# Kernel optimization log

Hardware: AMD Instinct MI355X
Metric: run time of the kernel (lower is better)

The kernel has to match this reference:

```python
import jax, jax.numpy as jnp
from jax import lax

D_MODEL = 1024
BATCH = 16
SEQ = 4096
DEPTH = 1
DEC_BATCH = 32
DEC_SEQ = 64
PAST_LEN = 4096

CHUNK = 64
Q_BLOCK = 128
HEAD_DIM = 64
N_HEADS_A = 8
N_KV_A = 2
N_IDX_HEADS = 8
IDX_DIM = 64
TOPK_MAX = 256
N_HEADS_B = 8
MIX_WIDTH = (N_HEADS_A + N_HEADS_B) * HEAD_DIM
ROT_DIM = HEAD_DIM // 4
ROPE_THETA = 500000.0
D_FF = 2816
LN_EPS = 1e-5
ALPHA = (2.0 * DEPTH) ** 0.25
BETA = (8.0 * DEPTH) ** -0.25
COL_SIZES = (N_HEADS_A * HEAD_DIM, N_KV_A * HEAD_DIM, N_KV_A * HEAD_DIM,
             N_IDX_HEADS * IDX_DIM, IDX_DIM, N_IDX_HEADS,
             N_HEADS_B * HEAD_DIM, N_HEADS_B * HEAD_DIM, N_HEADS_B * HEAD_DIM, N_HEADS_B)
N_IN = sum(COL_SIZES)


def layer_norm(x, g, b):
    xf = x.astype(jnp.float32)
    mu = jnp.mean(xf, axis=-1, keepdims=True)
    var = jnp.mean(jnp.square(xf - mu), axis=-1, keepdims=True)
    return ((xf - mu) * lax.rsqrt(var + LN_EPS) * g.astype(jnp.float32) + b.astype(jnp.float32)).astype(x.dtype)


def swiglu(x, w_gate, w_up, w_down):
    return (jax.nn.silu(x @ w_gate) * (x @ w_up)) @ w_down


def macaron_half(x, g, b, w_gate, w_up, w_down):
    return layer_norm(ALPHA * x + 0.5 * swiglu(x, w_gate, w_up, w_down), g, b)


def partial_rope(x, pos):
    half = ROT_DIM // 2
    inv_freq = ROPE_THETA ** (-jnp.arange(half, dtype=jnp.float32) * 2.0 / ROT_DIM)
    ang = pos.astype(jnp.float32)[:, None] * inv_freq[None, :]
    cos = jnp.cos(ang)[None, :, None, :].astype(x.dtype)
    sin = jnp.sin(ang)[None, :, None, :].astype(x.dtype)
    x1 = x[..., :half]
    x2 = x[..., half:ROT_DIM]
    return jnp.concatenate([x1 * cos - x2 * sin, x2 * cos + x1 * sin, x[..., ROT_DIM:]], axis=-1)


def project(h, pos, w_in, b_f):
    B, T = h.shape[0], h.shape[1]
    z = h @ w_in
    parts = []
    off = 0
    for s in COL_SIZES:
        parts.append(z[..., off:off + s])
        off += s
    q_a, k_a, v_a, q_i, k_i, w_i, q_b, k_b, v_b, f_b = parts
    q_a = partial_rope(q_a.reshape(B, T, N_HEADS_A, HEAD_DIM), pos)
    k_a = partial_rope(k_a.reshape(B, T, N_KV_A, HEAD_DIM), pos)
    v_a = v_a.reshape(B, T, N_KV_A, HEAD_DIM)
    q_i = partial_rope(q_i.reshape(B, T, N_IDX_HEADS, IDX_DIM), pos)
    k_i = partial_rope(k_i.reshape(B, T, 1, IDX_DIM), pos)[:, :, 0]
    w_i = w_i * (N_IDX_HEADS ** -0.5)
    q_b = q_b.reshape(B, T, N_HEADS_B, HEAD_DIM)
    k_b = k_b.reshape(B, T, N_HEADS_B, HEAD_DIM)
    v_b = v_b.reshape(B, T, N_HEADS_B, HEAD_DIM)
    logf_b = jax.nn.log_sigmoid((f_b + b_f).astype(jnp.float32))
    return q_a, k_a, v_a, q_i, k_i, w_i, q_b, k_b, v_b, logf_b


def dsa_block(q, qi, wi, qpos, k, v, ki, k_sel):
    B, Tq = q.shape[0], q.shape[1]
    S = k.shape[1]
    rel = jax.nn.relu(jnp.einsum('bthi,bsi->bths', qi, ki) * (IDX_DIM ** -0.5))
    score = jnp.einsum('bth,bths->bts', wi, rel).astype(jnp.float32)
    qchunk = qpos // CHUNK
    admissible = (jnp.arange(S, dtype=jnp.int32) // CHUNK)[None, :] <= qchunk[:, None]
    score = jnp.where(admissible[None], score, -jnp.inf)
    _, idx = lax.top_k(score, k_sel)
    valid = (idx // CHUNK) <= qchunk[None, :, None]
    kg = jax.vmap(lambda kk, ii: kk[ii])(k, idx)
    vg = jax.vmap(lambda vv, ii: vv[ii])(v, idx)
    qg = q.reshape(B, Tq, N_KV_A, N_HEADS_A // N_KV_A, HEAD_DIM)
    logits = jnp.einsum('bthgd,btnhd->bthgn', qg, kg).astype(jnp.float32) * (HEAD_DIM ** -0.5)
    logits = jnp.where(valid[:, :, None, None, :], logits, -jnp.inf)
    p = jax.nn.softmax(logits, axis=-1).astype(v.dtype)
    o = jnp.einsum('bthgn,btnhd->bthgd', p, vg)
    return o.reshape(B, Tq, N_HEADS_A * HEAD_DIM)


def fox_block(q, cq, qpos, k, v, ck_t):
    B, Tq = q.shape[0], q.shape[1]
    S = k.shape[1]
    logits = jnp.einsum('bthd,bshd->bhts', q, k).astype(jnp.float32) * (HEAD_DIM ** -0.5)
    bias = jnp.transpose(cq, (0, 2, 1))[..., :, None] - ck_t[..., None, :]
    causal = jnp.arange(S, dtype=jnp.int32)[None, :] <= qpos[:, None]
    logits = jnp.where(causal, logits + bias, -jnp.inf)
    p = jax.nn.softmax(logits, axis=-1).astype(v.dtype)
    o = jnp.einsum('bhts,bshd->bthd', p, v)
    return o.reshape(B, Tq, N_HEADS_B * HEAD_DIM)


def mixer_prompt(q_a, k_a, v_a, q_i, k_i, w_i, q_b, k_b, v_b, logf_b):
    B, T = q_a.shape[0], q_a.shape[1]
    nb = T // Q_BLOCK
    k_sel = min(TOPK_MAX, T // 4)
    pos = jnp.arange(T, dtype=jnp.int32)
    cum = jnp.cumsum(logf_b, axis=1)
    ck_t = jnp.transpose(cum, (0, 2, 1))

    def blocks(a):
        return jnp.moveaxis(a.reshape((B, nb, Q_BLOCK) + a.shape[2:]), 1, 0)

    def body(xs):
        qa, qi, wi, qb, cq, qpos = xs
        oa = dsa_block(qa, qi, wi, qpos, k_a, v_a, k_i, k_sel)
        ob = fox_block(qb, cq, qpos, k_b, v_b, ck_t)
        return jnp.concatenate([oa, ob], axis=-1)

    out = lax.map(body, (blocks(q_a), blocks(q_i), blocks(w_i), blocks(q_b), blocks(cum),
                         pos.reshape(nb, Q_BLOCK)))
    return jnp.moveaxis(out, 0, 1).reshape(B, T, MIX_WIDTH)


def mixer_sample(q_a, k_a, v_a, q_i, k_i, w_i, q_b, k_b, v_b, logf_b, pos,
                 c_k_a, c_v_a, c_kidx, c_k_b, c_v_b, c_logf):
    past = c_k_a.shape[1]
    ka_all = jnp.concatenate([c_k_a, k_a], axis=1)
    va_all = jnp.concatenate([c_v_a, v_a], axis=1)
    ki_all = jnp.concatenate([c_kidx, k_i], axis=1)
    kb_all = jnp.concatenate([c_k_b, k_b], axis=1)
    vb_all = jnp.concatenate([c_v_b, v_b], axis=1)
    L = ka_all.shape[1]
    k_sel = min(TOPK_MAX, L // 4)
    cum = jnp.cumsum(jnp.concatenate([c_logf.astype(jnp.float32), logf_b], axis=1), axis=1)
    oa = dsa_block(q_a, q_i, w_i, pos, ka_all, va_all, ki_all, k_sel)
    ob = fox_block(q_b, cum[:, past:], pos, kb_all, vb_all, jnp.transpose(cum, (0, 2, 1)))
    return jnp.concatenate([oa, ob], axis=-1)


def setup_inputs(seed: int = 0) -> dict:
    key = jax.random.key(seed)
    ks = jax.random.split(key, 24)
    f32 = jnp.float32
    nrm = lambda k, shape, scale: jax.random.normal(k, shape, f32) * scale
    cache_rows = (DEPTH, DEC_BATCH, PAST_LEN)
    return {
        "x_prompt": nrm(ks[0], (BATCH, SEQ, D_MODEL), 1.0),
        "x_sample": nrm(ks[1], (DEC_BATCH, DEC_SEQ, D_MODEL), 1.0),
        "cache_k_a": nrm(ks[2], cache_rows + (N_KV_A, HEAD_DIM), 1.0),
        "cache_v_a": nrm(ks[3], cache_rows + (N_KV_A, HEAD_DIM), 1.0),
        "cache_kidx_a": nrm(ks[4], cache_rows + (IDX_DIM,), 1.0),
        "cache_k_b": nrm(ks[5], cache_rows + (N_HEADS_B, HEAD_DIM), 1.0),
        "cache_v_b": nrm(ks[6], cache_rows + (N_HEADS_B, HEAD_DIM), 1.0),
        "cache_logf_b": jax.nn.log_sigmoid(jax.random.uniform(ks[7], cache_rows + (N_HEADS_B,), f32, 1.0, 5.0)
                                           + nrm(ks[8], cache_rows + (N_HEADS_B,), 1.0)),
        "w_in": nrm(ks[9], (DEPTH, D_MODEL, N_IN), D_MODEL ** -0.5),
        "b_f": jax.random.uniform(ks[10], (DEPTH, N_HEADS_B), f32, 1.0, 5.0),
        "w_out": nrm(ks[11], (DEPTH, MIX_WIDTH, D_MODEL), BETA * MIX_WIDTH ** -0.5),
        "ln1_g": 1.0 + nrm(ks[12], (DEPTH, D_MODEL), 0.05),
        "ln1_b": nrm(ks[13], (DEPTH, D_MODEL), 0.02),
        "ffn1_w_gate": nrm(ks[14], (DEPTH, D_MODEL, D_FF), D_MODEL ** -0.5),
        "ffn1_w_up": nrm(ks[15], (DEPTH, D_MODEL, D_FF), D_MODEL ** -0.5),
        "ffn1_w_down": nrm(ks[16], (DEPTH, D_FF, D_MODEL), BETA * D_FF ** -0.5),
        "ln2_g": 1.0 + nrm(ks[17], (DEPTH, D_MODEL), 0.05),
        "ln2_b": nrm(ks[18], (DEPTH, D_MODEL), 0.02),
        "ln3_g": 1.0 + nrm(ks[19], (DEPTH, D_MODEL), 0.05),
        "ln3_b": nrm(ks[20], (DEPTH, D_MODEL), 0.02),
        "ffn2_w_gate": nrm(ks[21], (DEPTH, D_MODEL, D_FF), D_MODEL ** -0.5),
        "ffn2_w_up": nrm(ks[22], (DEPTH, D_MODEL, D_FF), D_MODEL ** -0.5),
        "ffn2_w_down": nrm(ks[23], (DEPTH, D_FF, D_MODEL), BETA * D_FF ** -0.5),
    }


def reference(x_prompt, x_sample, cache_k_a, cache_v_a, cache_kidx_a, cache_k_b, cache_v_b, cache_logf_b,
              w_in, b_f, w_out, ln1_g, ln1_b, ffn1_w_gate, ffn1_w_up, ffn1_w_down,
              ln2_g, ln2_b, ln3_g, ln3_b, ffn2_w_gate, ffn2_w_up, ffn2_w_down):
    seq = x_prompt.shape[1]
    dec_seq = x_sample.shape[1]
    past = cache_k_a.shape[2]
    pos_p = jnp.arange(seq, dtype=jnp.int32)
    pos_s = past + jnp.arange(dec_seq, dtype=jnp.int32)
    xp = x_prompt
    xs = x_sample
    rows_p = []
    rows_s = []
    for l in range(DEPTH):
        hp = macaron_half(xp, ln1_g[l], ln1_b[l], ffn1_w_gate[l], ffn1_w_up[l], ffn1_w_down[l])
        qa, ka, va, qi, ki, wi, qb, kb, vb, lfb = project(hp, pos_p, w_in[l], b_f[l])
        mp = mixer_prompt(qa, ka, va, qi, ki, wi, qb, kb, vb, lfb)
        hp = layer_norm(ALPHA * hp + mp @ w_out[l], ln2_g[l], ln2_b[l])
        xp = macaron_half(hp, ln3_g[l], ln3_b[l], ffn2_w_gate[l], ffn2_w_up[l], ffn2_w_down[l])
        rows_p.append((ka, va, ki, kb, vb, lfb))
        hs = macaron_half(xs, ln1_g[l], ln1_b[l], ffn1_w_gate[l], ffn1_w_up[l], ffn1_w_down[l])
        qa, ka, va, qi, ki, wi, qb, kb, vb, lfb = project(hs, pos_s, w_in[l], b_f[l])
        ms = mixer_sample(qa, ka, va, qi, ki, wi, qb, kb, vb, lfb, pos_s,
                          cache_k_a[l], cache_v_a[l], cache_kidx_a[l], cache_k_b[l], cache_v_b[l], cache_logf_b[l])
        hs = layer_norm(ALPHA * hs + ms @ w_out[l], ln2_g[l], ln2_b[l])
        xs = macaron_half(hs, ln3_g[l], ln3_b[l], ffn2_w_gate[l], ffn2_w_up[l], ffn2_w_down[l])
        rows_s.append((ka, va, ki, kb, vb, lfb))
    new_k_a_p, new_v_a_p, new_kidx_p, new_k_b_p, new_v_b_p, new_logf_p = [jnp.stack(a, axis=0) for a in zip(*rows_p)]
    new_k_a_s, new_v_a_s, new_kidx_s, new_k_b_s, new_v_b_s, new_logf_s = [jnp.stack(a, axis=0) for a in zip(*rows_s)]
    y_prompt = xp
    y_sample = xs
    return (y_prompt, y_sample,
            new_k_a_p, new_v_a_p, new_kidx_p, new_k_b_p, new_v_b_p, new_logf_p,
            new_k_a_s, new_v_a_s, new_kidx_s, new_k_b_s, new_v_b_s, new_logf_s)
```

## Files before the change

kernel.hip:

```cpp
#include <hip/hip_runtime.h>
#include <hip/hip_cooperative_groups.h>
#include <cstdio>
#include <cstdint>
namespace cg = cooperative_groups;

constexpr int NP = 65536, NS = 2048, NTOK = NP + NS, DMODEL = 1024, DFF = 2816, NPROJ = 3072;
constexpr float ALPHA_RES = 1.189207115002721f;
constexpr float LNEPS = 1e-5f;
constexpr size_t O_YP = 0, O_YS = 67108864, O_KAP = 69206016, O_VAP = 77594624, O_KIP = 85983232, O_KBP = 90177536, O_VBP = 123731968,
                 O_LFP = 157286400, O_KAS = 157810688, O_VAS = 158072832, O_KIS = 158334976, O_KBS = 158466048, O_VBS = 159514624, O_LFS = 160563200;

namespace pg8 {
#define PG8_LAS __attribute__((address_space(3)))
typedef unsigned short bf16_t;
typedef short bf16x8 __attribute__((ext_vector_type(8)));
typedef float f32x4 __attribute__((ext_vector_type(4)));
typedef unsigned u32x4 __attribute__((ext_vector_type(4)));
constexpr int BM = 256, BK = 64, HALF = 128, HTB = HALF * BK * 2  , STAGE_BYTES = 8 * HTB, NXCD = 8, WGM = 8;

__host__ __device__ __forceinline__ int lds_byte(int r, int c) { const int st = (r >> 4) * 2 + (c >> 5), rr = r & 15, cc = c & 31, ob = rr * 64 + cc * 2; return st * 1024 + (ob ^ (((ob >> 9) & 1) << 5)); }
__host__ __device__ __forceinline__ void stage_rc(int b, int& R, int& C) { const int st = b / 1024, sb = b % 1024, swz = sb ^ (((sb >> 9) & 1) << 5); R = (st >> 1) * 16 + swz / 64; C = (st & 1) * 32 + (swz % 64) / 2; }
__host__ __device__ __forceinline__ int perm32(int rho) { const int n = rho >> 4, i = rho & 15; return 8 * (i >> 2) + 4 * n + (i & 3); }

struct Unit { int pm, pn; };
// ... 210 lines not shown
        if constexpr (ALIGN_EPI) { if (wr == 0) PG8_BAR; }
        if constexpr (!Epi::AFTER_DRAIN) { E(acc, cur, wr, wc, fr, fq); S.done(cur); }
        if (!has_next) break;
#pragma unroll
        for (int a = 0; a < 2; ++a)
#pragma unroll
            for (int b = 0; b < 2; ++b)
#pragma unroll
                for (int m = 0; m < 4; ++m)
#pragma unroll
                    for (int n = 0; n < 2; ++n) acc[a][b][m][n] = (f32x4){0.f, 0.f, 0.f, 0.f};
        cur = nxt; cA = nA; cB = nB; ++ui;
        if constexpr (ALIGN_EPI) { if (wr == 1) PG8_BAR; }
    }
    PG8_WAIT_V(0);
    if constexpr (!ALIGN_EPI) { if (wr == 0) PG8_BAR; }
    PG8_BAR;
    if constexpr (Epi::AFTER_DRAIN) { E.fused(acc, cur, wr, wc, fr, fq, lds, wid, lane); S.done(cur); }
#undef PG8_SA
#undef PG8_SB
#undef PG8_STAGE
#undef PG8_LDA
#undef PG8_LDB
#undef PG8_MMA
#undef PG8_WAIT_V
#undef PG8_WAIT_L
#undef PG8_BAR
#undef PG8_SCHED
}
}

#define LAS __attribute__((address_space(3)))
typedef unsigned short bf16_t;
typedef short bf16x8 __attribute__((ext_vector_type(8)));
typedef short s16x4 __attribute__((ext_vector_type(4)));
typedef float f32x4 __attribute__((ext_vector_type(4)));
typedef float f32x16 __attribute__((ext_vector_type(16)));
typedef unsigned u32x4 __attribute__((ext_vector_type(4)));
typedef unsigned u32x2 __attribute__((ext_vector_type(2)));
typedef LAS const char* lds_cptr;
typedef LAS char* lds_ptr;
using pg8::cvt_pk_bf16;

constexpr size_t MiB = 1u << 20;
constexpr size_t WS_CTL = 0, WS_ROPE = 1 * MiB, WS_W1C = 2 * MiB, WS_W1D = 14 * MiB, WS_W2C = 20 * MiB, WS_W2D = 32 * MiB, WS_WIN = 38 * MiB, WS_WOUT = 44 * MiB,
                 WS_WI = 46 * MiB, WS_CUMP = 51 * MiB, WS_CUMS = 53 * MiB, WS_BMS = 58 * MiB, WS_BMP = 60 * MiB, WS_XB = 92 * MiB, WS_H1B = 224 * MiB, WS_MIX = 356 * MiB,
                 WS_ACT = 488 * MiB, WS_KIC = 860 * MiB, WS_END = 876 * MiB;
constexpr int BMS_W = 66;
constexpr int LDS_BYTES = 147456;

#define BAR_LDS() asm volatile("s_waitcnt lgkmcnt(0)\n\ts_barrier" ::: "memory")
namespace att {
constexpr float C2 = 0.125f * 1.4426950408889634f, LOG2E = 1.4426950408889634f;
constexpr int L_KV = 0, L_CKT = 32768, L_WSF = 33280, L_Q = 35328, L_OST = 36864;
__device__ __forceinline__ int crow(int r, int hi) { return (r & 3) + 8 * (r >> 2) + 4 * hi; }
__device__ __forceinline__ s16x4 vtr(lds_cptr p) { typedef short v4i16_t __attribute__((ext_vector_type(4))); return __builtin_bit_cast(s16x4, __builtin_amdgcn_ds_read_tr16_b64_v4i16((LAS v4i16_t*)p)); }
__device__ __forceinline__ float xhalf_max(float m) { auto rr = __builtin_amdgcn_permlane32_swap(__float_as_uint(m), __float_as_uint(m), false, false); return fmaxf(__uint_as_float(rr[0]), __uint_as_float(rr[1])); }
__device__ __forceinline__ float xhalf_sum(float m) { auto rr = __builtin_amdgcn_permlane32_swap(__float_as_uint(m), __float_as_uint(m), false, false); return __uint_as_float(rr[0]) + __uint_as_float(rr[1]); }
__device__ __forceinline__ void qkt(f32x16& p0, f32x16& p1, lds_cptr Kslot, const bf16x8* qr, int r32, int hi) {
    lds_cptr kb = Kslot + hi * 1024 + r32 * 16;
#pragma unroll
    for (int d0 = 0; d0 < 4; ++d0) {
        const bf16x8 b0 = *(const LAS bf16x8*)(kb + d0 * 2048), b1 = *(const LAS bf16x8*)(kb + d0 * 2048 + 512);
        p0 = __builtin_amdgcn_mfma_f32_32x32x16_bf16(b0, qr[d0], p0, 0, 0, 0); p1 = __builtin_amdgcn_mfma_f32_32x32x16_bf16(b1, qr[d0], p1, 0, 0, 0);
    }
}
__device__ __forceinline__ void pv(f32x16* o, lds_cptr vp, const u32x4* pw) {
#pragma unroll
    for (int d0 = 0; d0 < 2; ++d0)
#pragma unroll
        for (int ks = 0; ks < 4; ++ks) {
            const s16x4 lo = vtr(vp + d0 * 4096 + ks * 1024), hi = vtr(vp + d0 * 4096 + ks * 1024 + 512);
            const bf16x8 b = (bf16x8){lo[0], lo[1], lo[2], lo[3], hi[0], hi[1], hi[2], hi[3]};
            o[d0] = __builtin_amdgcn_mfma_f32_32x32x16_bf16(__builtin_bit_cast(bf16x8, pw[ks]), b, o[d0], 0, 0, 0);
        }
}
struct WaveState { float m, l; f32x16 o[2]; };
__device__ __forceinline__ void ws_init(WaveState& s) { s.m = -INFINITY; s.l = 0.f; s.o[0] = f32x16{}; s.o[1] = f32x16{}; }
__device__ __forceinline__ void softmax_pv(WaveState& s, f32x16& p0, f32x16& p1, lds_cptr Vslot, LAS float* wsf, int lane, int r32, int hi) {
    float ra = fmaxf(p0[0], p1[0]), rb = fmaxf(p0[1], p1[1]);
#pragma unroll
    for (int r = 2; r < 16; r += 2) { ra = fmaxf(fmaxf(ra, p0[r]), p1[r]); rb = fmaxf(fmaxf(rb, p0[r + 1]), p1[r + 1]); }
    const float rm = xhalf_max(fmaxf(ra, rb));
    const bool upd = __any(rm > s.m + 8.0f);
    const float mn = upd ? fmaxf(s.m, rm) : s.m, ms = (mn == -INFINITY) ? 0.f : mn;
    const float alpha = __builtin_amdgcn_exp2f(s.m - ms);
    float sa = 0.f, sb = 0.f;
#pragma unroll
    for (int r = 0; r < 16; ++r) { p0[r] = __builtin_amdgcn_exp2f(p0[r] - ms); p1[r] = __builtin_amdgcn_exp2f(p1[r] - ms); sa += p0[r]; sb += p1[r]; }
    s.l = s.l * alpha + (sa + sb); s.m = mn;
    if (upd) {
        if (hi == 0) wsf[r32] = alpha;
#pragma unroll
        for (int j = 0; j < 4; ++j) { const f32x4 a = *(const LAS f32x4*)(wsf + 8 * j + 4 * hi);
#pragma unroll
            for (int i = 0; i < 4; ++i) { s.o[0][4 * j + i] *= a[i]; s.o[1][4 * j + i] *= a[i]; } }
    }
    u32x4 pw[4];
#pragma unroll
    for (int k = 0; k < 2; ++k) {
        pw[k]     = (u32x4){cvt_pk_bf16(p0[8 * k], p0[8 * k + 1]), cvt_pk_bf16(p0[8 * k + 2], p0[8 * k + 3]), cvt_pk_bf16(p0[8 * k + 4], p0[8 * k + 5]), cvt_pk_bf16(p0[8 * k + 6], p0[8 * k + 7])};
        pw[2 + k] = (u32x4){cvt_pk_bf16(p1[8 * k], p1[8 * k + 1]), cvt_pk_bf16(p1[8 * k + 2], p1[8 * k + 3]), cvt_pk_bf16(p1[8 * k + 4], p1[8 * k + 5]), cvt_pk_bf16(p1[8 * k + 6], p1[8 * k + 7])};
    }
    lds_cptr vp = Vslot + ((lane >> 4) & 1) * 32 + (lane & 3) * 8 + (4 * hi + ((lane & 15) >> 2)) * 64;
    pv(s.o, vp, pw);
}
__device__ __forceinline__ u32x4 pack8(f32x4 a, f32x4 b) { return (u32x4){cvt_pk_bf16(a[0], a[1]), cvt_pk_bf16(a[2], a[3]), cvt_pk_bf16(b[0], b[1]), cvt_pk_bf16(b[2], b[3])}; }
__device__ __forceinline__ void wave_store(WaveState& s, bf16_t* outp, LAS float* wsf, LAS bf16_t* stg, int lane, int r32, int hi) {
    const float lt = xhalf_sum(s.l);
    if (hi == 0) wsf[r32] = __builtin_amdgcn_rcpf(lt);
#pragma unroll
    for (int j = 0; j < 4; ++j) { const f32x4 a = *(const LAS f32x4*)(wsf + 8 * j + 4 * hi);
#pragma unroll
        for (int i = 0; i < 4; ++i) { const int r = 4 * j + i, orow = crow(r, hi);
            stg[orow * 64 + r32] = (bf16_t)(cvt_pk_bf16(s.o[0][r] * a[i], 0.f) & 0xffffu); stg[orow * 64 + 32 + r32] = (bf16_t)(cvt_pk_bf16(s.o[1][r] * a[i], 0.f) & 0xffffu); } }
#pragma unroll
    for (int i = 0; i < 4; ++i) { const int row = i * 8 + (lane >> 3), ch = lane & 7; const u32x4 v = *(const LAS u32x4*)(stg + row * 64 + ch * 8); *(u32x4*)(outp + (size_t)row * DMODEL + ch * 8) = v; }
}

struct SharedUnit {
    int NT, ncache; const float* Kc; const float* Vc; int pc; const bf16_t* Kn; const bf16_t* Vn; int pn;
    const bf16_t* qrow;
    bf16_t* outp;
    const float* ck; int qpos_w;
    const unsigned long long* bm;
    int ncw;
    int t0, dt;
};
template <int MODE> __device__ __forceinline__ void run_shared(const SharedUnit& U, lds_ptr lds) {
    const int tid = threadIdx.x, lane = tid & 63, r32 = lane & 31, hi = lane >> 5, wid = __builtin_amdgcn_readfirstlane(tid >> 6);
    LAS float* wsf = (LAS float*)(lds + L_WSF) + wid * 64; LAS bf16_t* stg = (LAS bf16_t*)(lds + L_OST) + wid * 2048;
    bf16x8 qr[4];
#pragma unroll
    for (int d0 = 0; d0 < 4; ++d0) { const u32x4 w = *(const u32x4*)(U.qrow + d0 * 16 + hi * 8); u32x4 o;
#pragma unroll
        for (int i = 0; i < 4; ++i) o[i] = cvt_pk_bf16(__uint_as_float(w[i] << 16) * C2, __uint_as_float(w[i] & 0xffff0000u) * C2);
        qr[d0] = __builtin_bit_cast(bf16x8, o); }
    WaveState st; ws_init(st);
    const int vkey = 16 * (wid & 3) + (lane >> 2), vd = (wid >> 2) * 32 + (lane & 3) * 8;
    f32x4 ak0, ak1, av0, av1, bk0, bk1, bv0, bv1; float ack = 0.f, bck = 0.f; unsigned long long abm = 0ull, bbm = 0ull, bmw0 = 0ull, bmw1 = 0ull;
#define SH_LOAD(S, i) do { const int t_ = tl; tl += U.dt; \
        if (t_ < U.ncache) { const float* kp = U.Kc + (size_t)(t_ * 64 + lane) * U.pc + wid * 8; const float* vp = U.Vc + (size_t)(t_ * 64 + vkey) * U.pc + vd; \
            S##k0 = *(const f32x4*)kp; S##k1 = *(const f32x4*)(kp + 4); S##v0 = *(const f32x4*)vp; S##v1 = *(const f32x4*)(vp + 4); } \
        else { const int tt = t_ - U.ncache; S##k0 = *(const f32x4*)(U.Kn + (size_t)(tt * 64 + lane) * U.pn + wid * 8); S##v0 = *(const f32x4*)(U.Vn + (size_t)(tt * 64 + vkey) * U.pn + vd); } \
        if (MODE == 0) { if (tid < 64) S##ck = U.ck[t_ * 64 + tid]; } else S##bm = U.bm[t_]; } while (0)
#define SH_WRITE(S, i, buf) do { const int t_ = tw; tw += U.dt; u32x4 kw, vw; \
        if (t_ < U.ncache) { kw = pack8(S##k0, S##k1); vw = pack8(S##v0, S##v1); } else { kw = __builtin_bit_cast(u32x4, S##k0); vw = __builtin_bit_cast(u32x4, S##v0); } \
        *(LAS u32x4*)(lds + L_KV + (buf) * 16384 + tid * 16) = kw; *(LAS u32x4*)(lds + L_KV + (buf) * 16384 + 8192 + tid * 16) = vw; \
        if (MODE == 0) { if (tid < 64) ((LAS float*)(lds + L_CKT))[(buf) * 64 + tid] = -S##ck * LOG2E; } else bmw##buf = S##bm; } while (0)
#define SH_COMPUTE(i, buf) do { const int t_ = tc; tc += U.dt; bool skip = wid >= U.ncw, partial = false; int qrel = 0; \
        if (MODE == 0) { const int k0 = t_ * 64; skip = skip || (k0 > U.qpos_w + 31); partial = k0 + 63 > U.qpos_w; qrel = U.qpos_w + r32 - k0; } \
        if (!skip) { f32x16 p0, p1; lds_cptr Ks = lds + L_KV + (buf) * 16384; \
            if (MODE == 0) { const LAS float* ckt = (const LAS float*)(lds + L_CKT) + (buf) * 64; \
                _Pragma("unroll") for (int j = 0; j < 4; ++j) { const f32x4 c0 = *(const LAS f32x4*)(ckt + 8 * j + 4 * hi), c1 = *(const LAS f32x4*)(ckt + 32 + 8 * j + 4 * hi); \
                    _Pragma("unroll") for (int e = 0; e < 4; ++e) { p0[4 * j + e] = c0[e]; p1[4 * j + e] = c1[e]; } } } \
            else { p0 = f32x16{}; p1 = f32x16{}; } \
            qkt(p0, p1, Ks, qr, r32, hi); \
            if (MODE == 0) { if (partial) { _Pragma("unroll") for (int r = 0; r < 16; ++r) { const int kv = crow(r, hi); if (kv > qrel) p0[r] = -INFINITY; if (kv + 32 > qrel) p1[r] = -INFINITY; } } } \
            else { const int w0 = (int)((unsigned)bmw##buf >> (4 * hi)), w1 = (int)((unsigned)(bmw##buf >> 32) >> (4 * hi)); \
                _Pragma("unroll") for (int r = 0; r < 16; ++r) { const unsigned m0 = (unsigned)__builtin_amdgcn_sbfe(w0, (r & 3) + 8 * (r >> 2), 1), m1 = (unsigned)__builtin_amdgcn_sbfe(w1, (r & 3) + 8 * (r >> 2), 1); \
                    p0[r] = __uint_as_float((__float_as_uint(p0[r]) & m0) | (0xff800000u & ~m0)); p1[r] = __uint_as_float((__float_as_uint(p1[r]) & m1) | (0xff800000u & ~m1)); } } \
            softmax_pv(st, p0, p1, Ks + 8192, wsf, lane, r32, hi); } } while (0)
    int tl = U.t0, tw = U.t0, tc = U.t0;
    SH_LOAD(a, 0); if (U.NT > 1) SH_LOAD(b, 1);
    SH_WRITE(a, 0, 0);
    BAR_LDS();
    for (int i = 0; i < U.NT; i += 2) {
        if (i + 2 < U.NT) SH_LOAD(a, i + 2);
        SH_COMPUTE(i, 0);
        if (i + 1 < U.NT) SH_WRITE(b, i + 1, 1);
        BAR_LDS();
        if (i + 1 >= U.NT) break;
        if (i + 3 < U.NT) SH_LOAD(b, i + 3);
        SH_COMPUTE(i + 1, 1);
        if (i + 2 < U.NT) SH_WRITE(a, i + 2, 0);
        BAR_LDS();
    }
    if (wid < U.ncw) wave_store(st, U.outp, wsf, stg, lane, r32, hi);
#undef SH_LOAD
#undef SH_WRITE
#undef SH_COMPUTE
}
}

namespace idx {
constexpr int SCP = 4164;
constexpr int L_QW = 8 * SCP * 4;
__device__ __forceinline__ unsigned tokey(float f) { const unsigned u = __float_as_uint(f); return (u & 0x80000000u) ? ~u : (u | 0x80000000u); }
__device__ __forceinline__ unsigned fromkey(unsigned k) { return (k & 0x80000000u) ? (k & 0x7fffffffu) : ~k; }
struct Ptrs { const bf16_t* QI; const bf16_t* KI; const bf16_t* KIC; const float* WI; unsigned long long* BMP; unsigned long long* BMS; };
__device__ __forceinline__ void run_unit(bool samp, int b, int c, int qsub, const Ptrs& P, lds_ptr lds) {
    const int tid = threadIdx.x, lane = tid & 63, n32 = lane & 31, hi = lane >> 5, wid = __builtin_amdgcn_readfirstlane(tid >> 6);
    const int n_adm = samp ? 4160 : (c + 1) * 64;
    const int tok0 = samp ? NP + b * 64 + qsub * 8 : b * 4096 + c * 64 + qsub * 8;
    unsigned long long* bmrow = samp ? P.BMS + (size_t)(b * 64 + qsub * 8 + wid) * BMS_W : P.BMP + (size_t)(tok0 + wid) * 64;
    if (n_adm <= 256) { if (lane < n_adm / 64) bmrow[lane] = ~0ull; BAR_LDS(); return; }
    LAS float* SC = (LAS float*)lds;
    bf16x8 af[2][4]; f32x4 wv[2][2][2];
    { const int ql = 2 * ((n32 >> 2) & 1) + (n32 >> 4), head = 4 * ((n32 >> 3) & 1) + (n32 & 3);
#pragma unroll
      for (int mt = 0; mt < 2; ++mt) {
#pragma unroll
          for (int ks = 0; ks < 4; ++ks) af[mt][ks] = *(const bf16x8*)(P.QI + (size_t)(tok0 + 4 * mt + ql) * 512 + head * 64 + 16 * ks + 8 * hi);
#pragma unroll
          for (int a = 0; a < 2; ++a) { const float* wp = P.WI + (size_t)(tok0 + 4 * mt + 2 * hi + a) * 16; wv[mt][a][0] = *(const f32x4*)wp; wv[mt][a][1] = *(const f32x4*)(wp + 4); }
      } }
    const int ntiles = n_adm / 32;
    const bf16_t* kbase = samp ? P.KIC + (size_t)b * 4096 * 64 : P.KI + (size_t)b * 4096 * 64;
    const bf16_t* knew = P.KI + (size_t)(NP + b * 64) * 64;
    bf16x8 ring[4][4];
// ... 64 lines not shown
    int need = 0;
    if (!exact) { T = hiv; need = 256 - chi; }
    need = __builtin_amdgcn_readfirstlane(need); T = UNI_F(T);
#undef UNI_F
    unsigned mlo = 0u, mhi = 0u; unsigned long long w64 = 0ull;
    if (need == 0) {
#pragma unroll
        for (int g_ = 0; g_ < 5; ++g_) if (g_ * 16 < nreg) {
#pragma unroll
            for (int jj = 0; jj < 16; ++jj) if (g_ * 16 + jj < 65) { const int j = g_ * 16 + jj; const unsigned long long sel = __ballot(sv[j] > T);
                if (j < 64) { mlo = (lane == j) ? (unsigned)sel : mlo; mhi = (lane == j) ? (unsigned)(sel >> 32) : mhi; } else w64 = sel; } }
    } else {
        for (int j = 0; j < 65; ++j) {
            float x = sv[0];
#pragma unroll
            for (int q = 1; q < 65; ++q) x = (q == j) ? sv[q] : x;
            unsigned long long sel = __ballot(x > T), eq = __ballot(x == T); const int ce = __popcll(eq);
            if (ce <= need) { sel |= eq; need -= ce; } else { while (need > 0) { const unsigned long long lb = eq & (~eq + 1ull); sel |= lb; eq ^= lb; --need; } }
            if (j < 64) { mlo = (lane == j) ? (unsigned)sel : mlo; mhi = (lane == j) ? (unsigned)(sel >> 32) : mhi; } else w64 = sel;
        }
    }
    const unsigned long long myw = ((unsigned long long)mhi << 32) | mlo;
    const int nwords = n_adm / 64;
    if (lane < nwords) bmrow[lane] = myw;
    if (nwords > 64 && lane == 0) bmrow[64] = w64;
    BAR_LDS();
}
}
typedef float f32x2 __attribute__((ext_vector_type(2)));
__device__ __forceinline__ float wave_sum(float v) {
#pragma unroll
    for (int o = 1; o < 64; o <<= 1) v += __shfl_xor(v, o);
    return v;
}
template <int MAP> __device__ __forceinline__ int maprow(int j) {
    if (MAP == 0) return j;
    if (MAP == 1) return (j >> 7) * 256 + (j & 127);
    if (MAP == 2) return (j >> 7) * 256 + 128 + (j & 127);
    return j < 1344 ? j : (j < 1352 ? 2880 + (j - 1344) : (j < 2888 ? j - 8 : j));
}
template <int MAP> __device__ __forceinline__ void transpose_item(const float* W, int K, int N, bf16_t* WT, LAS float* scr, int item, int lane) {
    const int nblk = (N + 31) / 32, kb = item / nblk, nb = item % nblk, k0 = 64 * kb, n0 = 32 * nb;
    const int col = n0 + (lane & 31);
#pragma unroll 8
    for (int i = 0; i < 32; ++i) { const int kk = 2 * i + (lane >> 5); scr[kk * 33 + (lane & 31)] = (col < N) ? W[(size_t)(k0 + kk) * N + col] : 0.f; }
    asm volatile("s_waitcnt lgkmcnt(0)" ::: "memory");
    const int c = lane & 7;
#pragma unroll
    for (int j = 0; j < 4; ++j) { const int n = (lane >> 3) + 8 * j; const LAS float* s = scr + (8 * c) * 33 + n;
        if (n0 + n < N) { u32x4 o; o.x = cvt_pk_bf16(s[0 * 33], s[1 * 33]); o.y = cvt_pk_bf16(s[2 * 33], s[3 * 33]); o.z = cvt_pk_bf16(s[4 * 33], s[5 * 33]); o.w = cvt_pk_bf16(s[6 * 33], s[7 * 33]);
            *(u32x4*)(WT + (size_t)maprow<MAP>(n0 + n) * K + k0 + 8 * c) = o; } }
    asm volatile("s_waitcnt lgkmcnt(0)" ::: "memory");
}
__device__ __forceinline__ void ln_row(const bf16_t* trow, const float* g, const float* bta, bf16_t* ob, float* of, int lane) {
    f32x4 v[4]; float s = 0.f;
#pragma unroll
    for (int j = 0; j < 2; ++j) { const u32x4 w = ((const u32x4*)trow)[lane + 64 * j];
        v[2 * j] = (f32x4){__uint_as_float(w.x << 16), __uint_as_float(w.x & 0xffff0000u), __uint_as_float(w.y << 16), __uint_as_float(w.y & 0xffff0000u)};
        v[2 * j + 1] = (f32x4){__uint_as_float(w.z << 16), __uint_as_float(w.z & 0xffff0000u), __uint_as_float(w.w << 16), __uint_as_float(w.w & 0xffff0000u)}; }
#pragma unroll
    for (int j = 0; j < 4; ++j) s += (v[j].x + v[j].y) + (v[j].z + v[j].w);
    const float mean = wave_sum(s) * (1.f / DMODEL); float s2 = 0.f;
#pragma unroll
    for (int j = 0; j < 4; ++j) { v[j] = v[j] - mean; s2 += (v[j].x * v[j].x + v[j].y * v[j].y) + (v[j].z * v[j].z + v[j].w * v[j].w); }
    const float rstd = 1.f / sqrtf(wave_sum(s2) * (1.f / DMODEL) + LNEPS);
#pragma unroll
    for (int j = 0; j < 2; ++j) { const int c0 = 8 * lane + 512 * j;
        const f32x4 y0 = v[2 * j] * rstd * *(const f32x4*)(g + c0) + *(const f32x4*)(bta + c0), y1 = v[2 * j + 1] * rstd * *(const f32x4*)(g + c0 + 4) + *(const f32x4*)(bta + c0 + 4);
        if (ob) { u32x4 w; w.x = cvt_pk_bf16(y0.x, y0.y); w.y = cvt_pk_bf16(y0.z, y0.w); w.z = cvt_pk_bf16(y1.x, y1.y); w.w = cvt_pk_bf16(y1.z, y1.w); *(u32x4*)(ob + c0) = w; }
        if (of) { *(f32x4*)(of + c0) = y0; *(f32x4*)(of + c0 + 4) = y1; } }
}
__device__ __forceinline__ void ln_phase(const bf16_t* T, const float* g, const float* b, bf16_t* ob, float* of, int gw, int ngw, int lane) {
    for (int r = gw; r < NTOK; r += ngw) ln_row(T + (size_t)r * DMODEL, g, b, ob ? ob + (size_t)r * DMODEL : nullptr, of ? of + (size_t)r * DMODEL : nullptr, lane);
}
__device__ __forceinline__ float logsigmoidf(float x) {
    const float y = __builtin_amdgcn_exp2f(-1.4426950408889634f * fabsf(x));
    const float l = (y < 1e-3f) ? y * (1.0f - y * (0.5f - y * 0.33333334f)) : 0.6931471805599453f * __builtin_amdgcn_logf(1.0f + y);
    return fminf(x, 0.f) - l;
}
__device__ __forceinline__ void cumsum_batch(const float* cache, int ncache, const float* fr, float* lo, const float* bfp, int per, float* dst, int lane) {
    const int st = lane * per, L = 64 * per;
    const f32x4 b0 = *(const f32x4*)bfp, b1 = *(const f32x4*)(bfp + 4);
    f32x4 s0 = {0.f, 0.f, 0.f, 0.f}, s1 = {0.f, 0.f, 0.f, 0.f};
#define CS_GET(e, v0, v1) do { if ((e) < ncache) { const float* p_ = cache + (size_t)(e) * 8; v0 = *(const f32x4*)p_; v1 = *(const f32x4*)(p_ + 4); } \
        else { const float* p_ = fr + (size_t)((e) - ncache) * 16; v0 = *(const f32x4*)p_ + b0; v1 = *(const f32x4*)(p_ + 4) + b1; \
            _Pragma("unroll") for (int q_ = 0; q_ < 4; ++q_) { v0[q_] = logsigmoidf(v0[q_]); v1[q_] = logsigmoidf(v1[q_]); } } } while (0)
    for (int i = 0; i < per; i += 8) {
        f32x4 v0[8], v1[8];
#pragma unroll
        for (int k = 0; k < 8; ++k) { const int e = st + ((i + k < per) ? i + k : per - 1); CS_GET(e, v0[k], v1[k]); }
#pragma unroll
        for (int k = 0; k < 8; ++k) if (i + k < per) { s0 += v0[k]; s1 += v1[k]; }
    }
    f32x4 i0 = s0, i1 = s1;
#pragma unroll
    for (int o = 1; o < 64; o <<= 1) {
#pragma unroll
        for (int q = 0; q < 4; ++q) { const float t0 = __shfl(i0[q], (lane - o) & 63), t1 = __shfl(i1[q], (lane - o) & 63); if (lane >= o) { i0[q] += t0; i1[q] += t1; } } }
    f32x4 r0 = i0 - s0, r1 = i1 - s1;
    for (int i = 0; i < per; i += 8) {
        f32x4 v0[8], v1[8];
#pragma unroll
        for (int k = 0; k < 8; ++k) { const int e = st + ((i + k < per) ? i + k : per - 1); CS_GET(e, v0[k], v1[k]); }
#pragma unroll
        for (int k = 0; k < 8; ++k) if (i + k < per) { const int e = st + i + k; r0 += v0[k]; r1 += v1[k];
            if (e >= ncache) { float* o_ = lo + (size_t)(e - ncache) * 8; *(f32x4*)o_ = v0[k]; *(f32x4*)(o_ + 4) = v1[k]; }
#pragma unroll
            for (int q = 0; q < 4; ++q) { dst[(size_t)q * L + e] = r0[q]; dst[(size_t)(q + 4) * L + e] = r1[q]; } }
    }
#undef CS_GET
}
__device__ __forceinline__ void sincos_small(double r, double& sn, double& cs) {
    const double r2 = r * r; double s = 1.0, c = 1.0;
#pragma unroll
    for (int k = 12; k >= 1; --k) { s = 1.0 - s * r2 / (double)((2 * k) * (2 * k + 1)); c = 1.0 - c * r2 / (double)((2 * k - 1) * (2 * k)); }
    sn = s * r; cs = c;
}

struct Args { const float* in[23]; float* out; unsigned char* ws; int ph_lo, ph_hi; };
constexpr int NPHASE = 12;
#define PROBE_R5 1
#define PROBE_R6 1

__global__ void __launch_bounds__(512, 2) mega(Args a) {
    extern __shared__ __attribute__((aligned(16))) unsigned char lds_raw[];
    LAS unsigned char* lds = (LAS unsigned char*)lds_raw;
    cg::grid_group grid = cg::this_grid();
    const int tid = threadIdx.x, lane = tid & 63, wid = __builtin_amdgcn_readfirstlane(tid >> 6);
    const int G = gridDim.x, gw = blockIdx.x * 8 + wid, ngw = G * 8;
    unsigned char* ws = a.ws; float* out = a.out;
#define ctl  ((unsigned*)(ws + WS_CTL))
#define ROPE ((float*)(ws + WS_ROPE))
#define W1C  ((bf16_t*)(ws + WS_W1C))
#define W1D  ((bf16_t*)(ws + WS_W1D))
#define W2C  ((bf16_t*)(ws + WS_W2C))
#define W2D  ((bf16_t*)(ws + WS_W2D))
#define WIN  ((bf16_t*)(ws + WS_WIN))
#define WOUT ((bf16_t*)(ws + WS_WOUT))
#define WI   ((float*)(ws + WS_WI))
#define CUMP ((float*)(ws + WS_CUMP))
#define CUMS ((float*)(ws + WS_CUMS))
#define BMS  ((unsigned long long*)(ws + WS_BMS))
#define BMP  ((unsigned long long*)(ws + WS_BMP))
#define XB   ((bf16_t*)(ws + WS_XB))
#define H1B  ((bf16_t*)(ws + WS_H1B))
#define MIX  ((bf16_t*)(ws + WS_MIX))
#define ACT  ((bf16_t*)(ws + WS_ACT))
#define Z    ACT
#define QA   (Z)
#define KA   (Z + (size_t)NTOK * 512)
#define VA   (Z + (size_t)NTOK * 640)
#define QI   (Z + (size_t)NTOK * 768)
#define KI   (Z + (size_t)NTOK * 1280)
#define QB   (Z + (size_t)NTOK * 1344)
#define KB   (Z + (size_t)NTOK * 1856)
#define VB   (Z + (size_t)NTOK * 2368)
#define H2B  XB
#define KIC  ((bf16_t*)(ws + WS_KIC))
    bf16_t* T = (bf16_t*)(ws + WS_END);
#define IN(k) (a.ph_lo <= (k) && (k) < a.ph_hi)
#define SEAM(k) do { if (IN(k) && IN((k) + 1)) grid.sync(); } while (0)

    if (IN(0)) {
        if (blockIdx.x == 0 && tid < 64) ctl[tid] = 0u;
        LAS float* scr = (LAS float*)(lds + wid * 16384);
        constexpr int I_G = 16 * 88, I_D = 44 * 32, I_IN = 16 * 91, I_O = 16 * 32, NIT = 6 * I_G + I_IN + I_O;
        for (int it = gw; it < NIT; it += ngw) {
            int r = it;
            if (r < I_G) { transpose_item<1>(a.in[13], 1024, DFF, W1C, scr, r, lane); continue; } r -= I_G;
            if (r < I_G) { transpose_item<2>(a.in[14], 1024, DFF, W1C, scr, r, lane); continue; } r -= I_G;
            if (r < I_D) { transpose_item<0>(a.in[15], DFF, 1024, W1D, scr, r, lane); continue; } r -= I_D;
            if (r < I_G) { transpose_item<1>(a.in[20], 1024, DFF, W2C, scr, r, lane); continue; } r -= I_G;
            if (r < I_G) { transpose_item<2>(a.in[21], 1024, DFF, W2C, scr, r, lane); continue; } r -= I_G;
            if (r < I_D) { transpose_item<0>(a.in[22], DFF, 1024, W2D, scr, r, lane); continue; } r -= I_D;
            if (r < I_IN) { transpose_item<3>(a.in[8], 1024, 2896, WIN, scr, r, lane); continue; } r -= I_IN;
            transpose_item<0>(a.in[10], 1024, 1024, WOUT, scr, r, lane);
        }
        const int gt = blockIdx.x * 512 + tid, ngt = G * 512;
        for (int i = gt; i < (NPROJ - 2896) * 1024 / 8; i += ngt) ((u32x4*)(WIN + (size_t)2896 * 1024))[i] = (u32x4){0u, 0u, 0u, 0u};
        for (int i = gt; i < NTOK * 128; i += ngt) {
            const int r = i >> 7, c8 = (i & 127) * 8; const float* src = (r < NP) ? a.in[0] + (size_t)r * 1024 + c8 : a.in[1] + (size_t)(r - NP) * 1024 + c8;
            ((u32x4*)XB)[i] = att::pack8(*(const f32x4*)src, *(const f32x4*)(src + 4)); }
        for (int i = gt; i < 32 * 4096 * 8; i += ngt) { const float* src = a.in[4] + (size_t)i * 8; ((u32x4*)KIC)[i] = att::pack8(*(const f32x4*)src, *(const f32x4*)(src + 4)); }
        for (int i = gt; i < 4160 * 8; i += ngt) {
            const int pos = i >> 3, f = i & 7;
            const double invd = (f == 0) ? 1.0 : (f == 1) ? 0.19392274474868576 : (f == 2) ? 0.03760603093086393 : (f == 3) ? 0.007292664737217109 : (f == 4) ? 0.001414213562373095
                              : (f == 5) ? 0.0002742481756762073 : (f == 6) ? 5.318295896944988e-05 : 1.031338537721246e-05;
            const float ang = (float)pos * (float)invd;
            const double ad = (double)ang, n = __builtin_rint(ad * 0.15915494309189535), rr = (ad - n * 6.283185307179586) - n * 2.4492935982947064e-16;
            double sn, cs; sincos_small(rr, sn, cs);
            ROPE[pos * 16 + f] = (float)cs; ROPE[pos * 16 + 8 + f] = (float)sn; }
    }
    SEAM(0);
    if (IN(1)) { pg8::Gemm g{XB, W1C, NTOK, 2 * DFF, 1024}; pg8::StaticOrder S; S.init(NTOK, 2 * DFF, G, (int)blockIdx.x); pg8::EpiSwiglu E{ACT};
        pg8::gemm_phase<pg8::EpiSwiglu, pg8::StaticOrder, true, true>(lds, g, S, E); }
    SEAM(1);
    if (IN(2)) { pg8::Gemm g{ACT, W1D, NTOK, 1024, DFF}; pg8::StaticOrder S; S.init(NTOK, 1024, G, (int)blockIdx.x); pg8::EpiRes<false> E{a.in[0], a.in[1], nullptr, T, 0.5f};
        pg8::gemm_phase<pg8::EpiRes<false>, pg8::StaticOrder, true, true>(lds, g, S, E); }
    SEAM(2);
    if (IN(3)) ln_phase(T, a.in[11], a.in[12], H1B, nullptr, gw, ngw, lane);
    SEAM(3);
    if (IN(4)) { pg8::Gemm g{H1B, WIN, NTOK, NPROJ, 1024}; pg8::StaticOrder S; S.init(NTOK, NPROJ, G, (int)blockIdx.x); pg8::EpiProj E{Z, WI, ROPE, out};
        pg8::gemm_phase<pg8::EpiProj, pg8::StaticOrder, true, true>(lds, g, S, E); }
    SEAM(4);
    if (IN(5)) for (int rep = 0; rep < PROBE_R5; ++rep) {
        if (rep) grid.sync();
        if (wid == 0 && blockIdx.x < 48) {
            const int s = (int)blockIdx.x;
            if (s < 16) cumsum_batch(a.in[7], 0, WI + (size_t)s * 4096 * 16 + 8, out + O_LFP + (size_t)s * 4096 * 8, a.in[9], 64, CUMP + (size_t)s * 8 * 4096, lane);
            else { const int b = s - 16; cumsum_batch(a.in[7] + (size_t)b * 4096 * 8, 4096, WI + (size_t)(NP + b * 64) * 16 + 8, out + O_LFS + (size_t)b * 64 * 8, a.in[9], 65, CUMS + (size_t)b * 8 * 4160, lane); }
        }
        const idx::Ptrs P{QI, KI, KIC, WI, BMP, BMS};
        LAS unsigned* qw = (LAS unsigned*)(lds + idx::L_QW);
        unsigned* ctr = ctl + (rep ? 2 : 0); unsigned unext = 0u;
        if (tid == 0) *qw = atomicAdd(ctr, 1u);
        BAR_LDS();
        for (;;) {
            const int u = (int)*qw; if (u >= 8448) break;
            if (tid == 0) unext = atomicAdd(ctr, 1u);
            if (u < 256) idx::run_unit(true, u >> 3, 0, u & 7, P, (lds_ptr)lds);
            else { const int j = u - 256, rem = j & 127; idx::run_unit(false, rem >> 3, 63 - (j >> 7), rem & 7, P, (lds_ptr)lds); }
            if (tid == 0) *qw = unext;
            BAR_LDS();
        }
    }
    SEAM(5);
    if (IN(6)) for (int rep = 0; rep < PROBE_R6; ++rep) {
        if (rep) grid.sync();
        const int r32 = lane & 31;
        for (int k = 0;; ++k) {
            const int u = k * G + ((k & 1) ? (G - 1 - (int)blockIdx.x) : (int)blockIdx.x); if (u >= 64 + 4352) break;
            att::SharedUnit U{}; U.ncw = 8; U.t0 = 0; U.dt = 1; U.Kc = a.in[2]; U.Vc = a.in[3]; U.pc = 128; U.Kn = KA; U.Vn = VA; U.pn = 128; U.ck = CUMP; U.bm = BMP;
            const int i = u - 64, grp = i / 17, w17 = i % 17;
            if (u < 64) {
                const int b = u >> 1, kvh = u & 1, g = wid & 3, half = wid >> 2, tokw = NP + b * 64 + 32 * half;
// ... 80 lines not shown
```

Measured before the change: 5.432 ms.

## Batch LDS loads before MFMAs, stage Q in LDS, batch LayerNorm row loads

The attention QK^T and PV helpers now issue all their LDS reads up front, followed by a scheduling barrier, so the MFMA chain does not stall on each load. The scaled query is staged in a per-wave LDS region instead of being held in registers, which lowers register pressure at the cost of extra LDS traffic. The lazy softmax rescale threshold is replaced by an exact running max, with the output rescale skipped only when every alpha equals one. LayerNorm now loads four rows per wave before reducing them, and the fp32-to-bf16 conversion loops get an unroll pragma, both to keep more memory requests in flight.

Measured after the change: 5.355 ms. No clear change (-1.4%).

```diff
diff --git a/kernel.hip b/kernel.hip
--- a/kernel.hip
+++ b/kernel.hip
@@ -286,26 +286,32 @@
 #define BAR_LDS() asm volatile("s_waitcnt lgkmcnt(0)\n\ts_barrier" ::: "memory")
 namespace att {
 constexpr float C2 = 0.125f * 1.4426950408889634f, LOG2E = 1.4426950408889634f;
-constexpr int L_KV = 0, L_CKT = 32768, L_WSF = 33280, L_Q = 35328, L_OST = 36864;
+constexpr int L_KV = 0, L_CKT = 32768, L_WSF = 33280, L_Q = 35328, L_OST = 36864, L_QST = 69632;
 __device__ __forceinline__ int crow(int r, int hi) { return (r & 3) + 8 * (r >> 2) + 4 * hi; }
 __device__ __forceinline__ s16x4 vtr(lds_cptr p) { typedef short v4i16_t __attribute__((ext_vector_type(4))); return __builtin_bit_cast(s16x4, __builtin_amdgcn_ds_read_tr16_b64_v4i16((LAS v4i16_t*)p)); }
 __device__ __forceinline__ float xhalf_max(float m) { auto rr = __builtin_amdgcn_permlane32_swap(__float_as_uint(m), __float_as_uint(m), false, false); return fmaxf(__uint_as_float(rr[0]), __uint_as_float(rr[1])); }
 __device__ __forceinline__ float xhalf_sum(float m) { auto rr = __builtin_amdgcn_permlane32_swap(__float_as_uint(m), __float_as_uint(m), false, false); return __uint_as_float(rr[0]) + __uint_as_float(rr[1]); }
-__device__ __forceinline__ void qkt(f32x16& p0, f32x16& p1, lds_cptr Kslot, const bf16x8* qr, int r32, int hi) {
+__device__ __forceinline__ void qkt(f32x16& p0, f32x16& p1, lds_cptr Kslot, lds_cptr qst, int lane, int r32, int hi) {
     lds_cptr kb = Kslot + hi * 1024 + r32 * 16;
-#pragma unroll
-    for (int d0 = 0; d0 < 4; ++d0) {
-        const bf16x8 b0 = *(const LAS bf16x8*)(kb + d0 * 2048), b1 = *(const LAS bf16x8*)(kb + d0 * 2048 + 512);
-        p0 = __builtin_amdgcn_mfma_f32_32x32x16_bf16(b0, qr[d0], p0, 0, 0, 0); p1 = __builtin_amdgcn_mfma_f32_32x32x16_bf16(b1, qr[d0], p1, 0, 0, 0);
-    }
+    bf16x8 b0[4], b1[4], q[4];
+#pragma unroll
+    for (int d0 = 0; d0 < 4; ++d0) { b0[d0] = *(const LAS bf16x8*)(kb + d0 * 2048); b1[d0] = *(const LAS bf16x8*)(kb + d0 * 2048 + 512); q[d0] = *(const LAS bf16x8*)(qst + d0 * 1024 + lane * 16); }
+    __builtin_amdgcn_sched_barrier(0);
+#pragma unroll
+    for (int d0 = 0; d0 < 4; ++d0) { p0 = __builtin_amdgcn_mfma_f32_32x32x16_bf16(b0[d0], q[d0], p0, 0, 0, 0); p1 = __builtin_amdgcn_mfma_f32_32x32x16_bf16(b1[d0], q[d0], p1, 0, 0, 0); }
 }
 __device__ __forceinline__ void pv(f32x16* o, lds_cptr vp, const u32x4* pw) {
-#pragma unroll
-    for (int d0 = 0; d0 < 2; ++d0)
-#pragma unroll
-        for (int ks = 0; ks < 4; ++ks) {
-            const s16x4 lo = vtr(vp + d0 * 4096 + ks * 1024), hi = vtr(vp + d0 * 4096 + ks * 1024 + 512);
-            const bf16x8 b = (bf16x8){lo[0], lo[1], lo[2], lo[3], hi[0], hi[1], hi[2], hi[3]};
+    s16x4 lo[2][4], hi[2][4];
+#pragma unroll
+    for (int ks = 0; ks < 4; ++ks)
+#pragma unroll
+        for (int d0 = 0; d0 < 2; ++d0) { lo[d0][ks] = vtr(vp + d0 * 4096 + ks * 1024); hi[d0][ks] = vtr(vp + d0 * 4096 + ks * 1024 + 512); }
+    __builtin_amdgcn_sched_barrier(0);
+#pragma unroll
+    for (int ks = 0; ks < 4; ++ks)
+#pragma unroll
+        for (int d0 = 0; d0 < 2; ++d0) {
+            const bf16x8 b = (bf16x8){lo[d0][ks][0], lo[d0][ks][1], lo[d0][ks][2], lo[d0][ks][3], hi[d0][ks][0], hi[d0][ks][1], hi[d0][ks][2], hi[d0][ks][3]};
             o[d0] = __builtin_amdgcn_mfma_f32_32x32x16_bf16(__builtin_bit_cast(bf16x8, pw[ks]), b, o[d0], 0, 0, 0);
         }
 }
@@ -316,14 +322,13 @@
 #pragma unroll
     for (int r = 2; r < 16; r += 2) { ra = fmaxf(fmaxf(ra, p0[r]), p1[r]); rb = fmaxf(fmaxf(rb, p0[r + 1]), p1[r + 1]); }
     const float rm = xhalf_max(fmaxf(ra, rb));
-    const bool upd = __any(rm > s.m + 8.0f);
-    const float mn = upd ? fmaxf(s.m, rm) : s.m, ms = (mn == -INFINITY) ? 0.f : mn;
+    const float mn = fmaxf(s.m, rm), ms = (mn == -INFINITY) ? 0.f : mn;
     const float alpha = __builtin_amdgcn_exp2f(s.m - ms);
     float sa = 0.f, sb = 0.f;
 #pragma unroll
     for (int r = 0; r < 16; ++r) { p0[r] = __builtin_amdgcn_exp2f(p0[r] - ms); p1[r] = __builtin_amdgcn_exp2f(p1[r] - ms); sa += p0[r]; sb += p1[r]; }
     s.l = s.l * alpha + (sa + sb); s.m = mn;
-    if (upd) {
+    if (__any(alpha != 1.0f)) {
         if (hi == 0) wsf[r32] = alpha;
 #pragma unroll
         for (int j = 0; j < 4; ++j) { const f32x4 a = *(const LAS f32x4*)(wsf + 8 * j + 4 * hi);
@@ -364,12 +369,12 @@
 template <int MODE> __device__ __forceinline__ void run_shared(const SharedUnit& U, lds_ptr lds) {
     const int tid = threadIdx.x, lane = tid & 63, r32 = lane & 31, hi = lane >> 5, wid = __builtin_amdgcn_readfirstlane(tid >> 6);
     LAS float* wsf = (LAS float*)(lds + L_WSF) + wid * 64; LAS bf16_t* stg = (LAS bf16_t*)(lds + L_OST) + wid * 2048;
-    bf16x8 qr[4];
+    lds_ptr qst = lds + L_QST + wid * 4096;
 #pragma unroll
     for (int d0 = 0; d0 < 4; ++d0) { const u32x4 w = *(const u32x4*)(U.qrow + d0 * 16 + hi * 8); u32x4 o;
 #pragma unroll
         for (int i = 0; i < 4; ++i) o[i] = cvt_pk_bf16(__uint_as_float(w[i] << 16) * C2, __uint_as_float(w[i] & 0xffff0000u) * C2);
-        qr[d0] = __builtin_bit_cast(bf16x8, o); }
+        *(LAS u32x4*)(qst + d0 * 1024 + lane * 16) = o; }
     WaveState st; ws_init(st);
     const int vkey = 16 * (wid & 3) + (lane >> 2), vd = (wid >> 2) * 32 + (lane & 3) * 8;
     f32x4 ak0, ak1, av0, av1, bk0, bk1, bv0, bv1; float ack = 0.f, bck = 0.f; unsigned long long abm = 0ull, bbm = 0ull, bmw0 = 0ull, bmw1 = 0ull;
@@ -389,7 +394,7 @@
                 _Pragma("unroll") for (int j = 0; j < 4; ++j) { const f32x4 c0 = *(const LAS f32x4*)(ckt + 8 * j + 4 * hi), c1 = *(const LAS f32x4*)(ckt + 32 + 8 * j + 4 * hi); \
                     _Pragma("unroll") for (int e = 0; e < 4; ++e) { p0[4 * j + e] = c0[e]; p1[4 * j + e] = c1[e]; } } } \
             else { p0 = f32x16{}; p1 = f32x16{}; } \
-            qkt(p0, p1, Ks, qr, r32, hi); \
+            qkt(p0, p1, Ks, qst, lane, r32, hi); \
             if (MODE == 0) { if (partial) { _Pragma("unroll") for (int r = 0; r < 16; ++r) { const int kv = crow(r, hi); if (kv > qrel) p0[r] = -INFINITY; if (kv + 32 > qrel) p1[r] = -INFINITY; } } } \
             else { const int w0 = (int)((unsigned)bmw##buf >> (4 * hi)), w1 = (int)((unsigned)(bmw##buf >> 32) >> (4 * hi)); \
                 _Pragma("unroll") for (int r = 0; r < 16; ++r) { const unsigned m0 = (unsigned)__builtin_amdgcn_sbfe(w0, (r & 3) + 8 * (r >> 2), 1), m1 = (unsigned)__builtin_amdgcn_sbfe(w1, (r & 3) + 8 * (r >> 2), 1); \
@@ -560,12 +565,12 @@
             *(u32x4*)(WT + (size_t)maprow<MAP>(n0 + n) * K + k0 + 8 * c) = o; } }
     asm volatile("s_waitcnt lgkmcnt(0)" ::: "memory");
 }
-__device__ __forceinline__ void ln_row(const bf16_t* trow, const float* g, const float* bta, bf16_t* ob, float* of, int lane) {
+__device__ __forceinline__ void ln_finish(const u32x4 w0, const u32x4 w1, const float* g, const float* bta, bf16_t* ob, float* of, int lane) {
     f32x4 v[4]; float s = 0.f;
-#pragma unroll
-    for (int j = 0; j < 2; ++j) { const u32x4 w = ((const u32x4*)trow)[lane + 64 * j];
-        v[2 * j] = (f32x4){__uint_as_float(w.x << 16), __uint_as_float(w.x & 0xffff0000u), __uint_as_float(w.y << 16), __uint_as_float(w.y & 0xffff0000u)};
-        v[2 * j + 1] = (f32x4){__uint_as_float(w.z << 16), __uint_as_float(w.z & 0xffff0000u), __uint_as_float(w.w << 16), __uint_as_float(w.w & 0xffff0000u)}; }
+    v[0] = (f32x4){__uint_as_float(w0.x << 16), __uint_as_float(w0.x & 0xffff0000u), __uint_as_float(w0.y << 16), __uint_as_float(w0.y & 0xffff0000u)};
+    v[1] = (f32x4){__uint_as_float(w0.z << 16), __uint_as_float(w0.z & 0xffff0000u), __uint_as_float(w0.w << 16), __uint_as_float(w0.w & 0xffff0000u)};
+    v[2] = (f32x4){__uint_as_float(w1.x << 16), __uint_as_float(w1.x & 0xffff0000u), __uint_as_float(w1.y << 16), __uint_as_float(w1.y & 0xffff0000u)};
+    v[3] = (f32x4){__uint_as_float(w1.z << 16), __uint_as_float(w1.z & 0xffff0000u), __uint_as_float(w1.w << 16), __uint_as_float(w1.w & 0xffff0000u)};
 #pragma unroll
     for (int j = 0; j < 4; ++j) s += (v[j].x + v[j].y) + (v[j].z + v[j].w);
     const float mean = wave_sum(s) * (1.f / DMODEL); float s2 = 0.f;
@@ -579,7 +584,13 @@
         if (of) { *(f32x4*)(of + c0) = y0; *(f32x4*)(of + c0 + 4) = y1; } }
 }
 __device__ __forceinline__ void ln_phase(const bf16_t* T, const float* g, const float* b, bf16_t* ob, float* of, int gw, int ngw, int lane) {
-    for (int r = gw; r < NTOK; r += ngw) ln_row(T + (size_t)r * DMODEL, g, b, ob ? ob + (size_t)r * DMODEL : nullptr, of ? of + (size_t)r * DMODEL : nullptr, lane);
+    for (int r0 = gw; r0 < NTOK; r0 += 4 * ngw) {
+        u32x4 w0[4], w1[4];
+#pragma unroll
+        for (int k = 0; k < 4; ++k) { const int r = (r0 + k * ngw < NTOK) ? r0 + k * ngw : r0; const u32x4* p = (const u32x4*)(T + (size_t)r * DMODEL); w0[k] = p[lane]; w1[k] = p[lane + 64]; }
+#pragma unroll
+        for (int k = 0; k < 4; ++k) { const int r = r0 + k * ngw; if (r < NTOK) ln_finish(w0[k], w1[k], g, b, ob ? ob + (size_t)r * DMODEL : ob, of ? of + (size_t)r * DMODEL : of, lane); }
+    }
 }
 __device__ __forceinline__ float logsigmoidf(float x) {
     const float y = __builtin_amdgcn_exp2f(-1.4426950408889634f * fabsf(x));
@@ -686,9 +697,11 @@
         }
         const int gt = blockIdx.x * 512 + tid, ngt = G * 512;
         for (int i = gt; i < (NPROJ - 2896) * 1024 / 8; i += ngt) ((u32x4*)(WIN + (size_t)2896 * 1024))[i] = (u32x4){0u, 0u, 0u, 0u};
+#pragma unroll 4
         for (int i = gt; i < NTOK * 128; i += ngt) {
             const int r = i >> 7, c8 = (i & 127) * 8; const float* src = (r < NP) ? a.in[0] + (size_t)r * 1024 + c8 : a.in[1] + (size_t)(r - NP) * 1024 + c8;
             ((u32x4*)XB)[i] = att::pack8(*(const f32x4*)src, *(const f32x4*)(src + 4)); }
+#pragma unroll 4
         for (int i = gt; i < 32 * 4096 * 8; i += ngt) { const float* src = a.in[4] + (size_t)i * 8; ((u32x4*)KIC)[i] = att::pack8(*(const f32x4*)src, *(const f32x4*)(src + 4)); }
         for (int i = gt; i < 4160 * 8; i += ngt) {
             const int pos = i >> 3, f = i & 7;
```
